# Kernel tuning notes

Measured on AMD Instinct MI355X. Metric: run time of the kernel, lower is better.

The kernel has to match this reference:

```python
"""Two-layer hybrid autoregressive decoder trunk with post-LN DeepNorm residuals.
Layer 0 (even): one combined input projection feeds two parallel head groups:
  A = multi-scale causal mean pooling (PoolFormer style, windows 2/4/8/16, pool(x) - x)
  B = multi-scale retention (RetNet, chunkwise recurrent form, rotary relative phase)
  whose outputs are concatenated into one output projection; then a PEER channel mixer.
Layer 1 (odd): HGRN2 gated linear recurrence with state expansion (chunkwise form),
  then a PEER channel mixer.
Each sub-layer: h <- LayerNorm(alpha * h + sublayer(h)).
Input x: (BATCH, SEQ, D_MODEL) float32. Output: (BATCH, SEQ, D_MODEL).
"""
import jax
import jax.numpy as jnp
from jax import lax

D_MODEL = 1024
BATCH = 8
SEQ = 4096
DEPTH = 2

POOL_WINDOWS = (2, 4, 8, 16)
N_POOL_GROUPS = len(POOL_WINDOWS)
POOL_WIDTH = D_MODEL // 2
POOL_GROUP = POOL_WIDTH // N_POOL_GROUPS
RET_HEADS = 4
RET_QK_DIM = 64
RET_V_DIM = 128
RET_WIDTH = RET_HEADS * RET_V_DIM
RET_CHUNK = 128
ROPE_BASE = 10000.0
AB_SPLITS = (POOL_WIDTH,
             POOL_WIDTH + RET_HEADS * RET_QK_DIM,
             POOL_WIDTH + 2 * RET_HEADS * RET_QK_DIM,
             POOL_WIDTH + 2 * RET_HEADS * RET_QK_DIM + RET_WIDTH)
AB_IN = POOL_WIDTH + 2 * RET_HEADS * RET_QK_DIM + 2 * RET_WIDTH
AB_OUT_IN = POOL_WIDTH + RET_WIDTH
HGRN_HEADS = 8
HGRN_EXPAND = 128
HGRN_FDIM = HGRN_HEADS * HGRN_EXPAND
HGRN_V_DIM = D_MODEL // HGRN_HEADS
HGRN_CHUNK = 32
C_SPLITS = (HGRN_FDIM, 2 * HGRN_FDIM, 2 * HGRN_FDIM + D_MODEL)
C_IN = 2 * HGRN_FDIM + 2 * D_MODEL
PEER_HEADS = 8
PEER_NKEYS = 128
PEER_EXPERTS = PEER_NKEYS * PEER_NKEYS
PEER_KEY_DIM = 256
PEER_HALF = PEER_KEY_DIM // 2
PEER_TOPK = 16
PEER_BLOCK = 128
DN_ALPHA = (2 * DEPTH) ** 0.25
DN_BETA = (8 * DEPTH) ** -0.25
LN_EPS = 1e-5
N_EVEN = (DEPTH + 1) // 2
N_ODD = DEPTH // 2


def layer_norm(x, g, b):
    xf = x.astype(jnp.float32)
    mu = xf.mean(-1, keepdims=True)
    var = jnp.square(xf - mu).mean(-1, keepdims=True)
    return ((xf - mu) * lax.rsqrt(var + LN_EPS) * g + b).astype(x.dtype)


def head_layernorm(o, g):
    B_, S_, H, d = o.shape
    mu = o.mean(-1, keepdims=True)
    var = jnp.square(o - mu).mean(-1, keepdims=True)
    return ((o - mu) * lax.rsqrt(var + LN_EPS)).reshape(B_, S_, H * d) * g


def head_rmsnorm(o, g):
    B_, S_, H, d = o.shape
    y = o * lax.rsqrt(jnp.square(o).mean(-1, keepdims=True) + LN_EPS)
    return y.reshape(B_, S_, H * d) * g


def to_chunks(t, chunk, heads):
    B_, S_ = t.shape[0], t.shape[1]
    t = t.astype(jnp.float32).reshape(B_, S_ // chunk, chunk, heads, -1)
    return t.transpose(1, 0, 3, 2, 4)


def from_chunks(t):
    N, B_, H, C, d = t.shape
    return t.transpose(1, 0, 3, 2, 4).reshape(B_, N * C, H, d)


def pool_mixer(u, pool_w, pool_scale):
    B_, S_, _ = u.shape
    ug = u.astype(jnp.float32).reshape(B_, S_, N_POOL_GROUPS, POOL_GROUP)
    count = jnp.arange(1, S_ + 1, dtype=jnp.float32)
    outs = []
    for gi, w in enumerate(POOL_WINDOWS):
        xg = ug[:, :, gi]
        cs = jnp.cumsum(xg, axis=1)
        lagged = jnp.pad(cs, ((0, 0), (w, 0), (0, 0)))[:, :S_]
        mean = (cs - lagged) / jnp.minimum(count, float(w))[None, :, None]
        outs.append(mean - xg)
    p = jnp.stack(outs, axis=2).astype(u.dtype)
    y = jnp.einsum('bsgc,gcd->bsgd', p, pool_w).reshape(B_, S_, POOL_WIDTH)
    return y * pool_scale


def rotary(x, pos):
    half = x.shape[-1] // 2
    inv = 1.0 / (ROPE_BASE ** jnp.linspace(0.0, 1.0, half, dtype=jnp.float32))
    ang = pos[:, None] * inv[None, :]
    cos = jnp.cos(ang)[None, :, None, :]
    sin = jnp.sin(ang)[None, :, None, :]
    xf = x.astype(jnp.float32)
    x1, x2 = xf[..., :half], xf[..., half:]
    return jnp.concatenate([x1 * cos - x2 * sin, x2 * cos + x1 * sin], axis=-1)


def retention(q, k, v):
    C = RET_CHUNK
    H = q.shape[2]
    log_gamma = jnp.log1p(-jnp.exp2(-5.0 - jnp.arange(H, dtype=jnp.float32)))
    idx = jnp.arange(C, dtype=jnp.float32)
    diff = idx[:, None] - idx[None, :]
    dmask = jnp.where(diff >= 0, jnp.exp(log_gamma[:, None, None] * jnp.maximum(diff, 0.0)), 0.0)
    q_decay = jnp.exp(log_gamma[:, None] * (idx[None, :] + 1.0))[None, :, :, None]
    k_decay = jnp.exp(log_gamma[:, None] * (C - 1.0 - idx[None, :]))[None, :, :, None]
    chunk_decay = jnp.exp(log_gamma * C)[None, :, None, None]
    qc, kc, vc = to_chunks(q, C, H), to_chunks(k, C, H), to_chunks(v, C, H)
    scores = jnp.einsum('nbhcd,nbhsd->nbhcs', qc, kc) * dmask
    intra = jnp.einsum('nbhcs,nbhse->nbhce', scores, vc)

    def step(state, inp):
        q_n, k_n, v_n = inp
        cross = jnp.einsum('bhcd,bhde->bhce', q_n, state) * q_decay
        state = state * chunk_decay + jnp.einsum('bhsd,bhse->bhde', k_n * k_decay, v_n)
        return state, cross

    state0 = jnp.zeros((q.shape[0], H, q.shape[3], v.shape[3]), jnp.float32)
    _, cross = lax.scan(step, state0, (qc, kc, vc))
    return from_chunks(intra + cross)


def hgrn2_chunkwise(q, k, v, logf):
    C, H = HGRN_CHUNK, HGRN_HEADS
    qc, kc, vc, lc = (to_chunks(t, C, H) for t in (q, k, v, logf))
    b = jnp.cumsum(lc, axis=3)
    b_last = b[:, :, :, -1:, :]
    q_in = qc * jnp.exp(b)
    k_in = kc * jnp.exp(-b)
    k_out = kc * jnp.exp(b_last - b)
    causal = jnp.tril(jnp.ones((C, C), dtype=bool))
    scores = jnp.where(causal, jnp.einsum('nbhcd,nbhsd->nbhcs', q_in, k_in), 0.0)
    intra = jnp.einsum('nbhcs,nbhse->nbhce', scores, vc)
    chunk_decay = jnp.exp(b_last[:, :, :, 0, :])

    def step(state, inp):
        q_n, k_n, v_n, d_n = inp
        cross = jnp.einsum('bhcd,bhde->bhce', q_n, state)
        state = state * d_n[..., None] + jnp.einsum('bhsd,bhse->bhde', k_n, v_n)
        return state, cross

    state0 = jnp.zeros((q.shape[0], H, HGRN_EXPAND, HGRN_V_DIM), jnp.float32)
    _, cross = lax.scan(step, state0, (q_in, k_out, vc, chunk_decay))
    return from_chunks(intra + cross)


def mixer_ab(x, w_in, pool_w, pool_scale, ret_norm_g, w_out):
    B_, S_, _ = x.shape
    h = x @ w_in
    u, q, k, v, g = jnp.split(h, AB_SPLITS, axis=-1)
    y_a = pool_mixer(u, pool_w, pool_scale)
    pos = jnp.arange(S_, dtype=jnp.float32)
    q = rotary(q.reshape(B_, S_, RET_HEADS, RET_QK_DIM), pos)
    k = rotary(k.reshape(B_, S_, RET_HEADS, RET_QK_DIM), pos) * (RET_QK_DIM ** -0.5)
    o = retention(q, k, v.reshape(B_, S_, RET_HEADS, RET_V_DIM))
    y_b = head_layernorm(o, ret_norm_g) * jax.nn.silu(g.astype(jnp.float32))
    y = jnp.concatenate([y_a.astype(x.dtype), y_b.astype(x.dtype)], axis=-1)
    return y @ w_out


def mixer_c(x, w_in, lower_bound, norm_g, w_out):
    h = x @ w_in
    q, fz, i, g = jnp.split(h, C_SPLITS, axis=-1)
    f = lower_bound + (1.0 - lower_bound) * jax.nn.sigmoid(fz.astype(jnp.float32))
    o = hgrn2_chunkwise(q, 1.0 - f, i, jnp.log(f))
    y = head_rmsnorm(o, norm_g) * jax.nn.silu(g.astype(jnp.float32))
    return y.astype(x.dtype) @ w_out


def peer(x, w_q, sub_keys, u_tab, v_tab):
    B_, S_, D = x.shape
    xb = x.reshape((B_ * S_) // PEER_BLOCK, PEER_BLOCK, D)
    kk = PEER_TOPK * PEER_TOPK

    def block(xt):
        T = xt.shape[0]
        q = (xt @ w_q).reshape(T, PEER_HEADS, 2, PEER_HALF)
        s = jnp.einsum('thpd,hpkd->thpk', q, sub_keys).astype(jnp.float32)
        s_top, i_top = lax.top_k(s, PEER_TOPK)
        cand = (s_top[:, :, 0, :, None] + s_top[:, :, 1, None, :]).reshape(T, PEER_HEADS, kk)
        cand_id = (i_top[:, :, 0, :, None] * PEER_NKEYS + i_top[:, :, 1, None, :]).reshape(T, PEER_HEADS, kk)
        best, pos = lax.top_k(cand, PEER_TOPK)
        eid = jnp.take_along_axis(cand_id, pos, axis=-1)
        gate = jax.nn.softmax(best, axis=-1)
        u_sel = jnp.take(u_tab, eid, axis=0)
        v_sel = jnp.take(v_tab, eid, axis=0)
        act = jax.nn.gelu(jnp.einsum('td,thkd->thk', xt, u_sel).astype(jnp.float32), approximate=False)
        coef = (gate * act).astype(xt.dtype)
        return jnp.einsum('thk,thkd->td', coef, v_sel)

    return lax.map(block, xb).reshape(B_, S_, D)


def setup_inputs(seed: int = 0) -> dict:
    key = jax.random.key(seed)
    ks = jax.random.split(key, 16)

    def nrm(k, shape, scale):
        return jax.random.normal(k, shape, jnp.float32) * scale

    return {
        "x": nrm(ks[0], (BATCH, SEQ, D_MODEL), 1.0),
        "ab_w_in": nrm(ks[1], (N_EVEN, D_MODEL, AB_IN), D_MODEL ** -0.5),
        "pool_w": nrm(ks[2], (N_EVEN, N_POOL_GROUPS, POOL_GROUP, POOL_GROUP), POOL_GROUP ** -0.5),
        "pool_scale": 1.0 + nrm(ks[3], (N_EVEN, POOL_WIDTH), 0.02),
        "ret_norm_g": 1.0 + nrm(ks[4], (N_EVEN, RET_WIDTH), 0.02),
        "ab_w_out": nrm(ks[5], (N_EVEN, AB_OUT_IN, D_MODEL), AB_OUT_IN ** -0.5 * DN_BETA),
        "c_w_in": nrm(ks[6], (N_ODD, D_MODEL, C_IN), D_MODEL ** -0.5),
        "hgrn_lb": nrm(ks[7], (DEPTH, HGRN_FDIM), 0.1),
        "hgrn_norm_g": 1.0 + nrm(ks[8], (N_ODD, HGRN_HEADS * HGRN_V_DIM), 0.02),
        "c_w_out": nrm(ks[9], (N_ODD, D_MODEL, D_MODEL), D_MODEL ** -0.5 * DN_BETA),
        "peer_w_q": nrm(ks[10], (DEPTH, D_MODEL, PEER_HEADS * PEER_KEY_DIM), D_MODEL ** -0.5),
        "peer_sub_keys": nrm(ks[11], (DEPTH, PEER_HEADS, 2, PEER_NKEYS, PEER_HALF), PEER_HALF ** -0.5),
        "peer_u": nrm(ks[12], (DEPTH, PEER_EXPERTS, D_MODEL), D_MODEL ** -0.5),
        "peer_v": nrm(ks[13], (DEPTH, PEER_EXPERTS, D_MODEL), PEER_HEADS ** -0.5 * DN_BETA),
        "ln_g": 1.0 + nrm(ks[14], (DEPTH, 2, D_MODEL), 0.02),
        "ln_b": nrm(ks[15], (DEPTH, 2, D_MODEL), 0.02),
    }


def reference(x, ab_w_in, pool_w, pool_scale, ret_norm_g, ab_w_out, c_w_in, hgrn_lb,
              hgrn_norm_g, c_w_out, peer_w_q, peer_sub_keys, peer_u, peer_v, ln_g, ln_b):
    lb_p = jax.nn.softmax(hgrn_lb.astype(jnp.float32), axis=0)
    lower_bounds = jnp.cumsum(lb_p, axis=0) - lb_p[0]
    h = x
    for layer in range(DEPTH):
        j = layer // 2
        if layer % 2 == 0:
            mix = mixer_ab(h, ab_w_in[j], pool_w[j], pool_scale[j], ret_norm_g[j], ab_w_out[j])
        else:
            mix = mixer_c(h, c_w_in[j], lower_bounds[layer], hgrn_norm_g[j], c_w_out[j])
        h = layer_norm(DN_ALPHA * h + mix.astype(h.dtype), ln_g[layer, 0], ln_b[layer, 0])
        ffn = peer(h, peer_w_q[layer], peer_sub_keys[layer], peer_u[layer], peer_v[layer])
        h = layer_norm(DN_ALPHA * h + ffn.astype(h.dtype), ln_g[layer, 1], ln_b[layer, 1])
    return h
```

## Files before the change

kernel.hip:

```cpp
#include <hip/hip_runtime.h>
#include <cstdio>
#include <cstdint>

#ifndef MK_N_LAUNCHES
#define MK_N_LAUNCHES 1
#endif
#ifdef PROBE_L2
constexpr int NPHASE = 22;
#else
constexpr int NPHASE = 21;
#endif
#ifndef DUP_MASK
#define DUP_MASK 0u
#endif
constexpr int N_LAUNCHES = MK_N_LAUNCHES;

constexpr int BATCH = 8, SEQ = 4096, D = 1024, T = BATCH * SEQ;
constexpr int AB_IN = 2048, C_IN = 4096, NEXP = 16384;
constexpr float LN_EPS = 1e-5f;
constexpr float ALPHA = 1.41421356237309515f;
constexpr int NWAVES = 8, NTHR = 512;

constexpr size_t MiB = 1u << 20;
constexpr size_t WS_CTL = 0, CTL_ZERO_BYTES = 1 * MiB;
// ... 1234 lines not shown
        if (has_next) { ne0 = EID[(size_t)tn * 128 + lane]; ne1 = EID[(size_t)tn * 128 + 64 + lane]; nc0 = COEF[(size_t)tn * 128 + lane]; nc1 = COEF[(size_t)tn * 128 + 64 + lane]; }
        unsigned short xs[16];
#pragma unroll
        for (int r = 0; r < 16; ++r) xs[r] = X[(size_t)t * D + 32 * ((r & 3) + 8 * (r >> 2) + 4 * hh) + n];
        float cm = fmaxf(fabsf(c0), fabsf(c1));
#pragma unroll
        for (int o = 1; o < 64; o <<= 1) cm = fmaxf(cm, __shfl_xor(cm, o));
        unsigned ex = (__float_as_uint(cm) >> 23) & 0xffu; ex = ex < 8u ? 8u : ex;
        const float S = __uint_as_float((261u - ex) << 23), invS = __uint_as_float((ex - 7u) << 23);
        const unsigned wq = (unsigned)__builtin_amdgcn_cvt_pk_fp8_f32(c0 * S, c1 * S, 0, false);
        const int rep0 = (int)((wq & 0xffu) * 0x01010101u), rep1 = (int)(((wq >> 8) & 0xffu) * 0x01010101u);
        f32x16 acc;
#pragma unroll
        for (int r = 0; r < 16; ++r) acc[r] = 0.f;
#pragma unroll
        for (int J = 0; J < 64; ++J) {
            const int ra = __builtin_amdgcn_readlane((J >> 5) ? rep1 : rep0, (2 * J) & 63), rb = __builtin_amdgcn_readlane((J >> 5) ? rep1 : rep0, ((2 * J) & 63) + 1);
            v8i A, B;
            A[0] = (int)ring[J & 15].x; A[1] = (int)ring[J & 15].y; A[2] = (int)ring[J & 15].z; A[3] = (int)ring[J & 15].w; A[4] = 0; A[5] = 0; A[6] = 0; A[7] = 0;
#pragma unroll
            for (int d = 0; d < 4; ++d) { B[d] = ra & (int)mask[d]; B[4 + d] = rb & (int)mask[d]; }
            acc = __builtin_amdgcn_mfma_scale_f32_32x32x64_f8f6f4(A, B, acc, 4, 0, 0, 0x7f7f7f7f, 0, 0x7f7f7f7f);
            if (J + 16 < 64) { VLOADA(J & 15, ((J + 16) >> 5) ? e1 : e0, (2 * (J + 16)) & 63) }
            else { VLOADA(J & 15, ne0, 2 * (J + 16 - 64)) }
            if ((J & 3) == 3) __builtin_amdgcn_sched_barrier(0);
        }
        float z[16]; float sm = 0.f;
#pragma unroll
        for (int r = 0; r < 16; ++r) { const float av = acc[r]; z[r] = ALPHA * bf2f(xs[r]) + av * invS; sm += z[r]; }
        const float mean = wave_sum(sm) * (1.f / D); float s2 = 0.f;
#pragma unroll
        for (int r = 0; r < 16; ++r) { z[r] -= mean; s2 += z[r] * z[r]; }
        const float rstd = 1.f / sqrtf(wave_sum(s2) * (1.f / D) + LN_EPS);
#pragma unroll
        for (int r = 0; r < 16; ++r) { const int col = 32 * ((r & 3) + 8 * (r >> 2) + 4 * hh) + n; const float o = z[r] * rstd * gl[r] + bl[r];
            if (FINAL) Of[(size_t)t * D + col] = o; else Ob[(size_t)t * D + col] = (bf16)f2bf(o); }
        if (!has_next) break;
        t = tn; e0 = ne0; e1 = ne1; c0 = nc0; c1 = nc1;
    }
#undef VLOADA
    }
}

__device__ __forceinline__ void phase_gather_u_mfma(LAS unsigned char* lds, const bf16* X, const int* EID, float* GATE, const unsigned char* U4, const float* DQU, const float* DQV) {
    const int tid = threadIdx.x, lane = tid & 63, wave = __builtin_amdgcn_readfirstlane(tid >> 6);
    const int gw = blockIdx.x * NWAVES + wave, NGW = gridDim.x * NWAVES;
    const int n = lane & 31, hh = lane >> 5;
    LAS unsigned char* rows = lds + wave * 18048;
    LAS unsigned char* x8 = rows + 16896;
    const unsigned laneoff = 16u * (unsigned)n;
    int t = gw;
    if (t < T) {
    int e0 = EID[(size_t)t * 128 + lane], e1 = EID[(size_t)t * 128 + 64 + lane];
    v4u ring[16];
#define ULOADA(slot, ereg, lb, j_) { const int ea_ = __builtin_amdgcn_readlane((ereg), (lb) + 2 * (j_)), eb_ = __builtin_amdgcn_readlane((ereg), (lb) + 2 * (j_) + 1); const int el_ = hh ? eb_ : ea_; \
        ring[slot] = *(const GAS v4u*)(U4 + (((unsigned)el_ << 9) + laneoff)); }
#pragma unroll
    for (int j = 0; j < 16; ++j) ULOADA(j, e0, 0, j)
    for (;;) {
        const int tn = t + NGW; const bool has_next = tn < T;
        int ne0 = e0, ne1 = e1;
        if (has_next) { ne0 = EID[(size_t)tn * 128 + lane]; ne1 = EID[(size_t)tn * 128 + 64 + lane]; }
        const float gt0 = GATE[(size_t)t * 128 + lane], gt1 = GATE[(size_t)t * 128 + 64 + lane];
        const float dqu0 = DQU[e0], dqu1 = DQU[e1], dqv0 = DQV[e0], dqv1 = DQV[e1];
        { const v4u xa = *((const GAS v4u*)(X + (size_t)t * D) + 2 * lane), xb = *((const GAS v4u*)(X + (size_t)t * D) + 2 * lane + 1);
          int w0 = 0, w1 = 0, w2 = 0, w3 = 0;
          w0 = __builtin_amdgcn_cvt_pk_fp8_f32(bflo(xa.x), bfhi(xa.x), w0, false); w0 = __builtin_amdgcn_cvt_pk_fp8_f32(bflo(xa.y), bfhi(xa.y), w0, true);
          w1 = __builtin_amdgcn_cvt_pk_fp8_f32(bflo(xa.z), bfhi(xa.z), w1, false); w1 = __builtin_amdgcn_cvt_pk_fp8_f32(bflo(xa.w), bfhi(xa.w), w1, true);
          w2 = __builtin_amdgcn_cvt_pk_fp8_f32(bflo(xb.x), bfhi(xb.x), w2, false); w2 = __builtin_amdgcn_cvt_pk_fp8_f32(bflo(xb.y), bfhi(xb.y), w2, true);
          w3 = __builtin_amdgcn_cvt_pk_fp8_f32(bflo(xb.z), bfhi(xb.z), w3, false); w3 = __builtin_amdgcn_cvt_pk_fp8_f32(bflo(xb.w), bfhi(xb.w), w3, true);
          *(LAS v4u*)(x8 + 16 * lane) = (v4u){(unsigned)w0, (unsigned)w1, (unsigned)w2, (unsigned)w3}; }
        float act0 = 0.f, act1 = 0.f;
        for (int q = 0; q < 4; ++q) {
#pragma unroll
            for (int j = 0; j < 16; ++j) *(LAS v4u*)(rows + hh * 528 + 16 * n + j * 1056) = ring[j];
            __builtin_amdgcn_sched_barrier(0);
            { const int qn = q + 1;
              const int er = (qn >= 4) ? ne0 : ((qn >> 1) ? e1 : e0); const int lb = (qn >= 4) ? 0 : 32 * (qn & 1);
#pragma unroll
              for (int j = 0; j < 16; ++j) ULOADA(j, er, lb, j) }
            __builtin_amdgcn_sched_barrier(0);
            f32x16 acc;
#pragma unroll
            for (int r = 0; r < 16; ++r) acc[r] = 0.f;
            unsigned xo = 16u * (unsigned)hh; asm volatile("" : "+v"(xo));
#pragma unroll 2
            for (int ks = 0; ks < 16; ++ks) {
                const v4u a4 = *(const LAS v4u*)(rows + n * 528 + 16 * hh + 32 * ks);
                const v4u b0 = *(const LAS v4u*)(x8 + xo + 64 * ks), b1 = *(const LAS v4u*)(x8 + xo + 64 * ks + 32);
                v8i A, B;
                A[0] = (int)a4.x; A[1] = (int)a4.y; A[2] = (int)a4.z; A[3] = (int)a4.w; A[4] = 0; A[5] = 0; A[6] = 0; A[7] = 0;
                B[0] = (int)b0.x; B[1] = (int)b0.y; B[2] = (int)b0.z; B[3] = (int)b0.w; B[4] = (int)b1.x; B[5] = (int)b1.y; B[6] = (int)b1.z; B[7] = (int)b1.w;
                acc = __builtin_amdgcn_mfma_scale_f32_32x32x64_f8f6f4(A, B, acc, 4, 0, 0, 0x7f7f7f7f, 0, 0x7f7f7f7f);
            }
            if (n == 0) {
#pragma unroll
                for (int r = 0; r < 16; ++r) { const float av = acc[r]; *(LAS float*)(x8 + 1024 + 4 * ((r & 3) + 8 * (r >> 2) + 4 * hh)) = av; }
            }
            const float act = *(const LAS float*)(x8 + 1024 + 4 * n);
            if (hh == (q & 1)) { if (q >> 1) act1 = act; else act0 = act; }
        }
        { const float a0 = act0 * dqu0, a1 = act1 * dqu1;
          GATE[(size_t)t * 128 + lane] = gt0 * (0.5f * a0 * (1.f + erff(a0 * 0.70710678118654752f))) * dqv0;
          GATE[(size_t)t * 128 + 64 + lane] = gt1 * (0.5f * a1 * (1.f + erff(a1 * 0.70710678118654752f))) * dqv1; }
        if (!has_next) break;
        t = tn; e0 = ne0; e1 = ne1;
    }
#undef ULOADA
    }
}
__device__ __forceinline__ void phase_hgrn_prep(unsigned char* ws, float* scratch  ) {
    const int tid = threadIdx.x, lane = tid & 63, wave = tid >> 6;
    const int gw = blockIdx.x * NWAVES + wave, NGW = gridDim.x * NWAVES;
    bf16* CQ = (bf16*)(ws + WS_CQ); bf16* CK = (bf16*)(ws + WS_CK); const bf16* CV = (const bf16*)(ws + WS_CV);
    bf16* KOT = (bf16*)scratch; bf16* VT = (bf16*)scratch + (size_t)T * D; float* DEC = (float*)(ws + WS_DEC);
    for (int item = gw; item < 1024 * 8; item += NGW) {
        const int g = item >> 3, h = item & 7; const size_t t0 = (size_t)g * 32;
        float k0[32], k1[32], b0[32], b1[32]; float c0 = 0.f, c1 = 0.f;
#pragma unroll
        for (int s2 = 0; s2 < 32; ++s2) { const size_t o = (t0 + s2) * D + h * 128 + 2 * lane;
            const unsigned kw = *(const GAS unsigned*)(CK + o), qw = *(const GAS unsigned*)(CQ + o);
            const float ka = bflo(kw), kb = bfhi(kw);
            c0 += __logf(1.f - ka); c1 += __logf(1.f - kb);
            k0[s2] = ka; k1[s2] = kb; b0[s2] = c0; b1[s2] = c1;
            *(GAS unsigned*)(CQ + o) = pk2(bflo(qw) * __expf(c0), bfhi(qw) * __expf(c1));
            *(GAS unsigned*)(CK + o) = pk2(ka * __expf(-c0), kb * __expf(-c1)); }
        { GAS v4u* r0 = (GAS v4u*)(KOT + ((size_t)g * 1024 + h * 128 + 2 * lane) * 32);
#pragma unroll
          for (int j = 0; j < 4; ++j) { v4u w;
              w.x = pk2(k0[8 * j + 0] * __expf(c0 - b0[8 * j + 0]), k0[8 * j + 1] * __expf(c0 - b0[8 * j + 1])); w.y = pk2(k0[8 * j + 2] * __expf(c0 - b0[8 * j + 2]), k0[8 * j + 3] * __expf(c0 - b0[8 * j + 3]));
              w.z = pk2(k0[8 * j + 4] * __expf(c0 - b0[8 * j + 4]), k0[8 * j + 5] * __expf(c0 - b0[8 * j + 5])); w.w = pk2(k0[8 * j + 6] * __expf(c0 - b0[8 * j + 6]), k0[8 * j + 7] * __expf(c0 - b0[8 * j + 7]));
              r0[j] = w; }
#pragma unroll
          for (int j = 0; j < 4; ++j) { v4u w;
              w.x = pk2(k1[8 * j + 0] * __expf(c1 - b1[8 * j + 0]), k1[8 * j + 1] * __expf(c1 - b1[8 * j + 1])); w.y = pk2(k1[8 * j + 2] * __expf(c1 - b1[8 * j + 2]), k1[8 * j + 3] * __expf(c1 - b1[8 * j + 3]));
              w.z = pk2(k1[8 * j + 4] * __expf(c1 - b1[8 * j + 4]), k1[8 * j + 5] * __expf(c1 - b1[8 * j + 5])); w.w = pk2(k1[8 * j + 6] * __expf(c1 - b1[8 * j + 6]), k1[8 * j + 7] * __expf(c1 - b1[8 * j + 7]));
              r0[4 + j] = w; } }
        *(GAS v2u*)(DEC + (size_t)g * 1024 + h * 128 + 2 * lane) = (v2u){__float_as_uint(__expf(c0)), __float_as_uint(__expf(c1))};
        { unsigned va[16], vb[16];
#pragma unroll
          for (int j = 0; j < 16; ++j) { const unsigned w0 = *(const GAS unsigned*)(CV + (t0 + 2 * j) * D + h * 128 + 2 * lane), w1 = *(const GAS unsigned*)(CV + (t0 + 2 * j + 1) * D + h * 128 + 2 * lane);
              va[j] = (w0 & 0xffffu) | (w1 << 16); vb[j] = (w0 >> 16) | (w1 & 0xffff0000u); }
          GAS v4u* r0 = (GAS v4u*)(VT + ((size_t)g * 1024 + h * 128 + 2 * lane) * 32);
#pragma unroll
          for (int j = 0; j < 4; ++j) { r0[j] = (v4u){va[4 * j], va[4 * j + 1], va[4 * j + 2], va[4 * j + 3]}; r0[4 + j] = (v4u){vb[4 * j], vb[4 * j + 1], vb[4 * j + 2], vb[4 * j + 3]}; } }
    }
}
__device__ __forceinline__ void phase_hgrn_scan(LAS unsigned char* lds, unsigned char* ws, const float* scratch) {
    const int tid = threadIdx.x, lane = tid & 63, wave = __builtin_amdgcn_readfirstlane(tid >> 6);
    const int c = lane & 31, hh = lane >> 5;
    const bf16* QI = (const bf16*)(ws + WS_CQ); const bf16* KI = (const bf16*)(ws + WS_CK);
    const bf16* KOT = (const bf16*)scratch; const bf16* VT = (const bf16*)scratch + (size_t)T * D; const float* DEC = (const float*)(ws + WS_DEC);
    bf16* O = (bf16*)(ws + WS_O);
    constexpr int BUF = 30720, O_KI = 0, O_QI = 8704, O_KOT = 17408, O_VT = 27648, O_DEC = 30208, O_ST = 3 * BUF, O_P = O_ST + 8704, NPIECE = 1696;
    for (int item = blockIdx.x; item < 256; item += gridDim.x) {
        const int es = item & 3, h = (item >> 2) & 7, b = item >> 5;
        __syncthreads();
        for (int i = tid; i < 8704 / 16; i += NTHR) *(LAS v4u*)(lds + O_ST + i * 16) = (v4u){0u, 0u, 0u, 0u};
        f32x16 S[4];
#pragma unroll
        for (int blk = 0; blk < 4; ++blk)
#pragma unroll
            for (int r = 0; r < 16; ++r) S[blk][r] = 0.f;
        v4u rg[5];
        const int lt = tid - 128;
        auto piece_src = [&](int n, int q) -> const GAS v4u* {
            const size_t gch = (size_t)b * 128 + n, t0 = gch * 32;
            if (q < 512) return (const GAS v4u*)(KI + (t0 + (q >> 4)) * D + h * 128 + 8 * (q & 15));
            if (q < 1024) { const int u = q - 512; return (const GAS v4u*)(QI + (t0 + (u >> 4)) * D + h * 128 + 8 * (u & 15)); }
            if (q < 1536) { const int u = q - 1024; return (const GAS v4u*)(KOT + (gch * 1024 + h * 128 + (u >> 2)) * 32 + 8 * (u & 3)); }
            if (q < 1664) { const int u = q - 1536; return (const GAS v4u*)(VT + (gch * 1024 + h * 128 + es * 32 + (u >> 2)) * 32 + 8 * (u & 3)); }
            return (const GAS v4u*)(DEC + gch * 1024 + h * 128 + 4 * (q - 1664));
        };
        auto piece_dst = [&](int q) -> int {
            if (q < 512) return O_KI + (q >> 4) * 272 + (q & 15) * 16;
            if (q < 1024) { const int u = q - 512; return O_QI + (u >> 4) * 272 + (u & 15) * 16; }
            if (q < 1536) { const int u = q - 1024; return O_KOT + (u >> 2) * 80 + (u & 3) * 16; }
            if (q < 1664) { const int u = q - 1536; return O_VT + (u >> 2) * 80 + (u & 3) * 16; }
            return O_DEC + (q - 1664) * 16;
        };
        auto load_chunk = [&](int n) {
            if (lt >= 0) {
#pragma unroll
                for (int i = 0; i < 5; ++i) { const int q = lt + 384 * i; if (q < NPIECE) rg[i] = *piece_src(n, q); }
            }
        };
        auto store_chunk = [&](int bufi) {
            if (lt >= 0) {
#pragma unroll
                for (int i = 0; i < 5; ++i) { const int q = lt + 384 * i; if (q < NPIECE) *(LAS v4u*)(lds + bufi * BUF + piece_dst(q)) = rg[i]; }
            }
        };
        auto scores = [&](int n) {
            LAS unsigned char* bp = lds + (n % 3) * BUF; LAS unsigned char* pi = lds + O_P + (n & 1) * 2560;
            f32x16 sc;
#pragma unroll
            for (int r = 0; r < 16; ++r) sc[r] = 0.f;
#pragma unroll
            for (int ks = 0; ks < 8; ++ks) { const bf16x8 kf = *(const LAS bf16x8*)(bp + O_KI + c * 272 + (16 * ks + 8 * hh) * 2);
                const bf16x8 qf = *(const LAS bf16x8*)(bp + O_QI + c * 272 + (16 * ks + 8 * hh) * 2);
                sc = __builtin_amdgcn_mfma_f32_32x32x16_bf16(kf, qf, sc, 0, 0, 0); }
#pragma unroll
            for (int g4 = 0; g4 < 4; ++g4) { float m[4];
#pragma unroll
                for (int q = 0; q < 4; ++q) { const float sv = sc[4 * g4 + q]; m[q] = (8 * g4 + 4 * hh + q <= c) ? sv : 0.f; }
                *(LAS v2u*)(pi + c * 80 + (8 * g4 + 4 * hh) * 2) = (v2u){pk2(m[0], m[1]), pk2(m[2], m[3])}; }
        };
        load_chunk(0); store_chunk(0); load_chunk(1); store_chunk(1); load_chunk(2);
        __syncthreads();
        if (wave == 1) scores(0);
        __syncthreads();
        for (int n = 0; n < 128; ++n) {
            if (n + 2 < 128) store_chunk((n + 2) % 3);
            if (n + 3 < 128) load_chunk(n + 3);
            if (wave == 1 && n + 1 < 128) scores(n + 1);
            if (wave == 0) {
                LAS unsigned char* bp = lds + (n % 3) * BUF; LAS unsigned char* pi = lds + O_P + (n & 1) * 2560;
                const size_t t0 = ((size_t)b * 128 + n) * 32;
                bf16x8 vf[2];
                f32x16 o;
#pragma unroll
                for (int r = 0; r < 16; ++r) o[r] = 0.f;
#pragma unroll
                for (int ks = 0; ks < 2; ++ks) { const bf16x8 pf = *(const LAS bf16x8*)(pi + c * 80 + (16 * ks + 8 * hh) * 2);
                    vf[ks] = *(const LAS bf16x8*)(bp + O_VT + c * 80 + (16 * ks + 8 * hh) * 2);
                    o = __builtin_amdgcn_mfma_f32_32x32x16_bf16(pf, vf[ks], o, 0, 0, 0); }
#pragma unroll
                for (int ks = 0; ks < 8; ++ks) { const bf16x8 qf = *(const LAS bf16x8*)(bp + O_QI + c * 272 + (16 * ks + 8 * hh) * 2);
                    const bf16x8 sf = *(const LAS bf16x8*)(lds + O_ST + c * 272 + (16 * ks + 8 * hh) * 2);
                    o = __builtin_amdgcn_mfma_f32_32x32x16_bf16(qf, sf, o, 0, 0, 0); }
#pragma unroll
                for (int r = 0; r < 16; ++r) { const float ov = o[r]; O[(t0 + (r & 3) + 8 * (r >> 2) + 4 * hh) * D + h * 128 + es * 32 + c] = (bf16)f2bf(ov); }
#pragma unroll
                for (int blk = 0; blk < 4; ++blk) {
#pragma unroll
                    for (int g4 = 0; g4 < 4; ++g4) { const f32x4 dv = *(const LAS f32x4*)(bp + O_DEC + (32 * blk + 8 * g4 + 4 * hh) * 4);
                        S[blk][4 * g4 + 0] *= dv.x; S[blk][4 * g4 + 1] *= dv.y; S[blk][4 * g4 + 2] *= dv.z; S[blk][4 * g4 + 3] *= dv.w; }
#pragma unroll
                    for (int ks = 0; ks < 2; ++ks) { const bf16x8 af = *(const LAS bf16x8*)(bp + O_KOT + (32 * blk + c) * 80 + (16 * ks + 8 * hh) * 2);
                        S[blk] = __builtin_amdgcn_mfma_f32_32x32x16_bf16(af, vf[ks], S[blk], 0, 0, 0); }
#pragma unroll
                    for (int g4 = 0; g4 < 4; ++g4) { const float s0 = S[blk][4 * g4 + 0], s1 = S[blk][4 * g4 + 1], s2 = S[blk][4 * g4 + 2], s3 = S[blk][4 * g4 + 3];
                        *(LAS v2u*)(lds + O_ST + c * 272 + (32 * blk + 8 * g4 + 4 * hh) * 2) = (v2u){pk2(s0, s1), pk2(s2, s3)}; }
                }
            }
            __syncthreads();
        }
    }
}
__device__ __forceinline__ void phase_hgrn_norm(const float* norm_g, unsigned char* ws) {
    const int tid = threadIdx.x, lane = tid & 63, wave = tid >> 6;
    const int gw = blockIdx.x * NWAVES + wave, NGW = gridDim.x * NWAVES;
    const bf16* O = (const bf16*)(ws + WS_O); const bf16* CG = (const bf16*)(ws + WS_CG); bf16* Y2 = (bf16*)(ws + WS_Y2);
    for (int t = gw; t < T; t += NGW) {
        const v4u a0 = *((const GAS v4u*)(O + (size_t)t * D) + lane * 2), a1 = *((const GAS v4u*)(O + (size_t)t * D) + lane * 2 + 1);
        const v4u g0 = *((const GAS v4u*)(CG + (size_t)t * D) + lane * 2), g1 = *((const GAS v4u*)(CG + (size_t)t * D) + lane * 2 + 1);
        float o[16], gv[16];
        o[0] = bflo(a0.x); o[1] = bfhi(a0.x); o[2] = bflo(a0.y); o[3] = bfhi(a0.y); o[4] = bflo(a0.z); o[5] = bfhi(a0.z); o[6] = bflo(a0.w); o[7] = bfhi(a0.w);
        o[8] = bflo(a1.x); o[9] = bfhi(a1.x); o[10] = bflo(a1.y); o[11] = bfhi(a1.y); o[12] = bflo(a1.z); o[13] = bfhi(a1.z); o[14] = bflo(a1.w); o[15] = bfhi(a1.w);
        gv[0] = bflo(g0.x); gv[1] = bfhi(g0.x); gv[2] = bflo(g0.y); gv[3] = bfhi(g0.y); gv[4] = bflo(g0.z); gv[5] = bfhi(g0.z); gv[6] = bflo(g0.w); gv[7] = bfhi(g0.w);
        gv[8] = bflo(g1.x); gv[9] = bfhi(g1.x); gv[10] = bflo(g1.y); gv[11] = bfhi(g1.y); gv[12] = bflo(g1.z); gv[13] = bfhi(g1.z); gv[14] = bflo(g1.w); gv[15] = bfhi(g1.w);
        float sq = 0.f;
#pragma unroll
        for (int j = 0; j < 16; ++j) sq += o[j] * o[j];
        sq += __shfl_xor(sq, 1); sq += __shfl_xor(sq, 2); sq += __shfl_xor(sq, 4);
        const float r = 1.f / sqrtf(sq * (1.f / 128.f) + LN_EPS);
        float y[16];
#pragma unroll
        for (int j = 0; j < 16; ++j) { const float sg = gv[j] / (1.f + expf(-gv[j])); y[j] = o[j] * r * norm_g[lane * 16 + j] * sg; }
        v4u w0, w1; w0.x = pk2(y[0], y[1]); w0.y = pk2(y[2], y[3]); w0.z = pk2(y[4], y[5]); w0.w = pk2(y[6], y[7]);
        w1.x = pk2(y[8], y[9]); w1.y = pk2(y[10], y[11]); w1.z = pk2(y[12], y[13]); w1.w = pk2(y[14], y[15]);
        *((GAS v4u*)(Y2 + (size_t)t * D) + lane * 2) = w0; *((GAS v4u*)(Y2 + (size_t)t * D) + lane * 2 + 1) = w1;
    }
}

struct Args { const float* in[16]; float* out; unsigned char* ws; int ph_lo, ph_hi, li, pad; };
__global__ void __launch_bounds__(NTHR, 2) mk_fwd(Args args) {
    extern __shared__ __attribute__((aligned(16))) unsigned char lds_raw[];
    LAS unsigned char* lds = (LAS unsigned char*)lds_raw;
    volatile LAS unsigned* MISC = (volatile LAS unsigned*)(lds + MISC_OFF);
    const int tid = threadIdx.x;
    unsigned char* ws = args.ws;
    gu32* ctl = (gu32*)(ws + WS_CTL);
    if (tid < 32) ((LAS unsigned*)(lds + MISC_OFF))[tid] = 0u;
    __syncthreads();
    XcdBarrier bar; bar.bar = (unsigned*)ctl + CW_BAR; bar.x = 0; bar.st = nullptr;
    if (N_LAUNCHES == 1) bar = xcd_barrier_post((unsigned*)ctl + CW_BAR, MISC + 8);
    const int lo = args.ph_lo, hi = args.ph_hi;
#define IN(k) (lo <= (k) && (k) < hi)
#define SEAM(k) do { if (IN(k) && IN((k) + 1)) xcd_barrier(bar); } while (0)
    const float* const* in = args.in;
    bf16* XB = (bf16*)(ws + WS_XB); bf16* H0 = (bf16*)(ws + WS_H0); bf16* Y = (bf16*)(ws + WS_Y); bf16* H1 = (bf16*)(ws + WS_H1);
    int* EID = (int*)(ws + WS_EID); float* GATE = (float*)(ws + WS_GATE);
    bf16* Z = (bf16*)args.out;

    int ph_ = 0;
#define PH_BEGIN if (lo <= ph_ && ph_ < hi) for (int rep_ = 0; rep_ < 1 + (int)((DUP_MASK >> ph_) & 1u); ++rep_) {
#define PH_END } if (lo <= ph_ && ph_ + 1 < hi) xcd_barrier(bar); ++ph_;
      PH_BEGIN phase_prologue(lds, in, ws); phase_convert_tables(in[12], in[13], ws); PH_END
      PH_BEGIN pg8::Gemm g{XB, (const bf16*)(ws + WS_WABIN), T, AB_IN, D}; pg8::StaticOrder S; S.init(T, AB_IN, (int)gridDim.x, (int)blockIdx.x); pg8::EpiBf16<0> E{H0, AB_IN, nullptr, 0, 0, 1.f};
                     pg8::gemm_phase<pg8::EpiBf16<0>, pg8::StaticOrder, true, true>(lds, g, S, E); PH_END
      PH_BEGIN phase_ret_local(lds, ws); PH_END
      PH_BEGIN phase_ret_prefix(ws); PH_END
      PH_BEGIN phase_ret_out_pool_fast(lds, in, ws); PH_END
      PH_BEGIN pg8::Gemm g{Y, (const bf16*)(ws + WS_WABOUT), T, D, D}; pg8::StaticOrder S; S.init(T, D, (int)gridDim.x, (int)blockIdx.x); pg8::EpiResidF32 E{XB, Z};
                     pg8::gemm_phase<pg8::EpiResidF32, pg8::StaticOrder, true, true>(lds, g, S, E); PH_END
      PH_BEGIN phase_ln(Z, H1, in[14], in[15]); PH_END
      PH_BEGIN pg8::Gemm g{H1, (const bf16*)(ws + WS_WQ), T, 2048, D}; pg8::StaticOrder S; S.init(T, 2048, (int)gridDim.x, (int)blockIdx.x); pg8::EpiBf16<0> E{H0  , 2048, nullptr, 0, 0, 1.f};
                     pg8::gemm_phase<pg8::EpiBf16<0>, pg8::StaticOrder, true, true>(lds, g, S, E); PH_END
      PH_BEGIN phase_topk_fast(lds, H0, (const bf16*)(ws + WS_KEYS), EID, GATE); PH_END
      PH_BEGIN phase_gather_u_mfma(lds, H1, EID, GATE, ws + WS_U8, (const float*)(ws + WS_DQU), (const float*)(ws + WS_DQV)); PH_END
      PH_BEGIN phase_gather_v_mfma<false>(H1, EID, GATE, ws + WS_V8, in[14] + D, in[15] + D, XB  , nullptr); PH_END
#ifdef PROBE_L2
    PH_BEGIN phase_gather_v<false, PROBE_L2>(H1, EID, GATE, ws + WS_V8, in[14] + D, in[15] + D, Y  , nullptr); PH_END
#endif
      PH_BEGIN pg8::Gemm g{XB, (const bf16*)(ws + WS_WCIN), T, C_IN, D}; pg8::StaticOrder S; S.init(T, C_IN, (int)gridDim.x, (int)blockIdx.x);
                      pg8::EpiCInF E2{(bf16*)(ws + WS_CQ), (bf16*)(ws + WS_CK), (bf16*)(ws + WS_CV), (bf16*)(ws + WS_CG), (const float*)(ws + WS_LB)};
                      pg8::gemm_phase<pg8::EpiCInF, pg8::StaticOrder, true, true>(lds, g, S, E2); PH_END
      PH_BEGIN phase_hgrn_prep(ws, args.out); PH_END
      PH_BEGIN phase_hgrn_scan(lds, ws, args.out); PH_END
      PH_BEGIN phase_hgrn_norm(in[8], ws); PH_END
      PH_BEGIN pg8::Gemm g{(const bf16*)(ws + WS_Y2), (const bf16*)(ws + WS_WCOUT), T, D, D}; pg8::StaticOrder S; S.init(T, D, (int)gridDim.x, (int)blockIdx.x); pg8::EpiResidF32 E{XB, Z};
                      pg8::gemm_phase<pg8::EpiResidF32, pg8::StaticOrder, true, true>(lds, g, S, E); PH_END
      PH_BEGIN phase_ln(Z, H1  , in[14] + 2 * D, in[15] + 2 * D); PH_END
      PH_BEGIN pg8::Gemm g{H1, (const bf16*)(ws + WS_WQ) + (size_t)2048 * D, T, 2048, D}; pg8::StaticOrder S; S.init(T, 2048, (int)gridDim.x, (int)blockIdx.x); pg8::EpiBf16<0> E{(bf16*)(ws + WS_Q1), 2048, nullptr, 0, 0, 1.f};
                      pg8::gemm_phase<pg8::EpiBf16<0>, pg8::StaticOrder, true, true>(lds, g, S, E); PH_END
      PH_BEGIN phase_topk_fast(lds, (const bf16*)(ws + WS_Q1), (const bf16*)(ws + WS_KEYS) + (size_t)8 * 2 * 128 * 128, EID, GATE); PH_END
      PH_BEGIN phase_gather_u_mfma(lds, H1, EID, GATE, ws + WS_U8 + (size_t)NEXP * 512, (const float*)(ws + WS_DQU) + NEXP, (const float*)(ws + WS_DQV) + NEXP); PH_END
      PH_BEGIN phase_gather_v_mfma<true>(H1, EID, GATE, ws + WS_V8 + (size_t)NEXP * 512, in[14] + 3 * D, in[15] + 3 * D, nullptr, args.out); PH_END
#undef PH_BEGIN
#undef PH_END
#undef IN
#undef SEAM
}

extern "C" void kernel_launch(void* const* d_in, const int* in_sizes, int n_in, void* d_out, int out_size, void* d_ws, size_t ws_size, hipStream_t stream) {
    static int grid = 0;
    if (grid == 0) {
        if (n_in != 16 || in_sizes[0] != T * D || out_size != T * D || ws_size < WS_END) { fprintf(stderr, "kernel_launch: unexpected problem (n_in %d, in0 %d, out %d, ws %zu); nothing launched\n", n_in, n_in > 0 ? in_sizes[0] : -1, out_size, ws_size); grid = -1; return; }
        int dev = 0, cus = 0;
        if (hipGetDevice(&dev) != hipSuccess || hipDeviceGetAttribute(&cus, hipDeviceAttributeMultiprocessorCount, dev) != hipSuccess) { grid = -1; return; }
        if (hipFuncSetAttribute((const void*)mk_fwd, hipFuncAttributeMaxDynamicSharedMemorySize, LDS_BYTES) != hipSuccess) { fprintf(stderr, "kernel_launch: hipFuncSetAttribute failed\n"); grid = -1; return; }
        (void)hipGetLastError();
        grid = cus;
    }
    if (grid < 0) return;
    if (hipMemsetAsync((char*)d_ws + WS_CTL, 0, CTL_ZERO_BYTES, stream) != hipSuccess) return;
    Args a{};
    for (int i = 0; i < 16; ++i) a.in[i] = (const float*)d_in[i];
    a.out = (float*)d_out; a.ws = (unsigned char*)d_ws;
    for (int li = 0; li < N_LAUNCHES; ++li) {
        a.ph_lo = (N_LAUNCHES == 1) ? 0 : li; a.ph_hi = (N_LAUNCHES == 1) ? NPHASE : li + 1; a.li = li;
        hipLaunchKernelGGL(mk_fwd, dim3(grid), dim3(NTHR), LDS_BYTES, stream, a);
        if (hipPeekAtLastError() != hipSuccess) { fprintf(stderr, "kernel_launch: launch %d failed\n", li); break; }
    }
}
```

Before: 2.557 ms.

## Restructure HGRN scan: staged output via LDS, wave-specialized loads, batched MFMA operands

Reworks the HGRN chunkwise scan phase. Output rows are now staged in an LDS double buffer and written to global memory as packed 16-byte stores by a separate wave, one chunk later, replacing the scattered 2-byte bf16 stores the compute wave made before. Loader waves get fixed, simpler address patterns instead of the generic piece-index lambdas, and work items are remapped across blocks. LDS operand loads are grouped ahead of the MFMA chains behind sched_barriers so latency is hidden. The costs are more LDS use, extra registers for the hoisted fragments, and a trailing store after the loop.

Measured after the change: 2.510 ms. About the same (-1.9%).

```diff
diff --git a/kernel.hip b/kernel.hip
--- a/kernel.hip
+++ b/kernel.hip
@@ -1410,9 +1410,9 @@
     const bf16* QI = (const bf16*)(ws + WS_CQ); const bf16* KI = (const bf16*)(ws + WS_CK);
     const bf16* KOT = (const bf16*)scratch; const bf16* VT = (const bf16*)scratch + (size_t)T * D; const float* DEC = (const float*)(ws + WS_DEC);
     bf16* O = (bf16*)(ws + WS_O);
-    constexpr int BUF = 30720, O_KI = 0, O_QI = 8704, O_KOT = 17408, O_VT = 27648, O_DEC = 30208, O_ST = 3 * BUF, O_P = O_ST + 8704, NPIECE = 1696;
+    constexpr int BUF = 30720, O_KI = 0, O_QI = 8704, O_KOT = 17408, O_VT = 27648, O_DEC = 30208, O_ST = 3 * BUF, O_P = O_ST + 8704, O_OB = O_P + 5120  ;
     for (int item = blockIdx.x; item < 256; item += gridDim.x) {
-        const int es = item & 3, h = (item >> 2) & 7, b = item >> 5;
+        const int pair = (item & 7) * 8 + (item >> 5), es = (item >> 3) & 3, h = pair & 7, b = pair >> 3;
         __syncthreads();
         for (int i = tid; i < 8704 / 16; i += NTHR) *(LAS v4u*)(lds + O_ST + i * 16) = (v4u){0u, 0u, 0u, 0u};
         f32x16 S[4];
@@ -1421,32 +1421,31 @@
 #pragma unroll
             for (int r = 0; r < 16; ++r) S[blk][r] = 0.f;
         v4u rg[5];
-        const int lt = tid - 128;
-        auto piece_src = [&](int n, int q) -> const GAS v4u* {
+        const int lw = wave - 2; const int lane0 = lane;
+        auto load_chunk = [&](int n) {
+            int lane = lane0; asm volatile("" : "+v"(lane));
             const size_t gch = (size_t)b * 128 + n, t0 = gch * 32;
-            if (q < 512) return (const GAS v4u*)(KI + (t0 + (q >> 4)) * D + h * 128 + 8 * (q & 15));
-            if (q < 1024) { const int u = q - 512; return (const GAS v4u*)(QI + (t0 + (u >> 4)) * D + h * 128 + 8 * (u & 15)); }
-            if (q < 1536) { const int u = q - 1024; return (const GAS v4u*)(KOT + (gch * 1024 + h * 128 + (u >> 2)) * 32 + 8 * (u & 3)); }
-            if (q < 1664) { const int u = q - 1536; return (const GAS v4u*)(VT + (gch * 1024 + h * 128 + es * 32 + (u >> 2)) * 32 + 8 * (u & 3)); }
-            return (const GAS v4u*)(DEC + gch * 1024 + h * 128 + 4 * (q - 1664));
-        };
-        auto piece_dst = [&](int q) -> int {
-            if (q < 512) return O_KI + (q >> 4) * 272 + (q & 15) * 16;
-            if (q < 1024) { const int u = q - 512; return O_QI + (u >> 4) * 272 + (u & 15) * 16; }
-            if (q < 1536) { const int u = q - 1024; return O_KOT + (u >> 2) * 80 + (u & 3) * 16; }
-            if (q < 1664) { const int u = q - 1536; return O_VT + (u >> 2) * 80 + (u & 3) * 16; }
-            return O_DEC + (q - 1664) * 16;
-        };
-        auto load_chunk = [&](int n) {
-            if (lt >= 0) {
-#pragma unroll
-                for (int i = 0; i < 5; ++i) { const int q = lt + 384 * i; if (q < NPIECE) rg[i] = *piece_src(n, q); }
+            if (lw >= 0 && lw < 4) { const bf16* src = ((lw < 2) ? KI : QI) + (t0 + (lw & 1) * 16 + (lane >> 4)) * D + h * 128 + 8 * (lane & 15);
+#pragma unroll
+                for (int i = 0; i < 4; ++i) rg[i] = *(const GAS v4u*)(src + (size_t)(4 * i) * D);
+                if (lw == 1 && lane < 32) rg[4] = *(const GAS v4u*)(DEC + gch * 1024 + h * 128 + 4 * lane);
+            } else if (lw >= 4) { const bf16* src = KOT + (gch * 1024 + h * 128 + (lw - 4) * 64 + (lane >> 2)) * 32 + 8 * (lane & 3);
+#pragma unroll
+                for (int i = 0; i < 4; ++i) rg[i] = *(const GAS v4u*)(src + (size_t)(16 * i) * 32);
+                rg[4] = *(const GAS v4u*)(VT + (gch * 1024 + h * 128 + es * 32 + (lw - 4) * 16 + (lane >> 2)) * 32 + 8 * (lane & 3));
             }
         };
         auto store_chunk = [&](int bufi) {
-            if (lt >= 0) {
-#pragma unroll
-                for (int i = 0; i < 5; ++i) { const int q = lt + 384 * i; if (q < NPIECE) *(LAS v4u*)(lds + bufi * BUF + piece_dst(q)) = rg[i]; }
+            int lane = lane0; asm volatile("" : "+v"(lane));
+            LAS unsigned char* bp = lds + bufi * BUF;
+            if (lw >= 0 && lw < 4) { LAS unsigned char* dst = bp + ((lw < 2) ? O_KI : O_QI) + ((lw & 1) * 16 + (lane >> 4)) * 272 + (lane & 15) * 16;
+#pragma unroll
+                for (int i = 0; i < 4; ++i) *(LAS v4u*)(dst + (4 * i) * 272) = rg[i];
+                if (lw == 1 && lane < 32) *(LAS v4u*)(bp + O_DEC + 16 * lane) = rg[4];
+            } else if (lw >= 4) { LAS unsigned char* dst = bp + O_KOT + ((lw - 4) * 64 + (lane >> 2)) * 80 + (lane & 3) * 16;
+#pragma unroll
+                for (int i = 0; i < 4; ++i) *(LAS v4u*)(dst + (16 * i) * 80) = rg[i];
+                *(LAS v4u*)(bp + O_VT + ((lw - 4) * 16 + (lane >> 2)) * 80 + (lane & 3) * 16) = rg[4];
             }
         };
         auto scores = [&](int n) {
@@ -1454,10 +1453,12 @@
             f32x16 sc;
 #pragma unroll
             for (int r = 0; r < 16; ++r) sc[r] = 0.f;
-#pragma unroll
-            for (int ks = 0; ks < 8; ++ks) { const bf16x8 kf = *(const LAS bf16x8*)(bp + O_KI + c * 272 + (16 * ks + 8 * hh) * 2);
-                const bf16x8 qf = *(const LAS bf16x8*)(bp + O_QI + c * 272 + (16 * ks + 8 * hh) * 2);
-                sc = __builtin_amdgcn_mfma_f32_32x32x16_bf16(kf, qf, sc, 0, 0, 0); }
+            bf16x8 kf[8], qf[8];
+#pragma unroll
+            for (int ks = 0; ks < 8; ++ks) { kf[ks] = *(const LAS bf16x8*)(bp + O_KI + c * 272 + (16 * ks + 8 * hh) * 2); qf[ks] = *(const LAS bf16x8*)(bp + O_QI + c * 272 + (16 * ks + 8 * hh) * 2); }
+            __builtin_amdgcn_sched_barrier(0);
+#pragma unroll
+            for (int ks = 0; ks < 8; ++ks) sc = __builtin_amdgcn_mfma_f32_32x32x16_bf16(kf[ks], qf[ks], sc, 0, 0, 0);
 #pragma unroll
             for (int g4 = 0; g4 < 4; ++g4) { float m[4];
 #pragma unroll
@@ -1472,6 +1473,14 @@
             if (n + 2 < 128) store_chunk((n + 2) % 3);
             if (n + 3 < 128) load_chunk(n + 3);
             if (wave == 1 && n + 1 < 128) scores(n + 1);
+            if (wave == 2 && n > 0) {
+                const int row = lane >> 1, half = lane & 1; const LAS f32x4* ob = (const LAS f32x4*)(lds + O_OB + ((n - 1) & 1) * 4096 + row * 128 + half * 64);
+                const f32x4 v0 = ob[0], v1 = ob[1], v2 = ob[2], v3 = ob[3];
+                const size_t tp = ((size_t)b * 128 + (n - 1)) * 32 + row;
+                GAS v4u* op = (GAS v4u*)(O + tp * D + h * 128 + es * 32 + half * 16);
+                op[0] = (v4u){pk2(v0.x, v0.y), pk2(v0.z, v0.w), pk2(v1.x, v1.y), pk2(v1.z, v1.w)};
+                op[1] = (v4u){pk2(v2.x, v2.y), pk2(v2.z, v2.w), pk2(v3.x, v3.y), pk2(v3.z, v3.w)};
+            }
             if (wave == 0) {
                 LAS unsigned char* bp = lds + (n % 3) * BUF; LAS unsigned char* pi = lds + O_P + (n & 1) * 2560;
                 const size_t t0 = ((size_t)b * 128 + n) * 32;
@@ -1479,31 +1488,56 @@
                 f32x16 o;
 #pragma unroll
                 for (int r = 0; r < 16; ++r) o[r] = 0.f;
-#pragma unroll
-                for (int ks = 0; ks < 2; ++ks) { const bf16x8 pf = *(const LAS bf16x8*)(pi + c * 80 + (16 * ks + 8 * hh) * 2);
-                    vf[ks] = *(const LAS bf16x8*)(bp + O_VT + c * 80 + (16 * ks + 8 * hh) * 2);
-                    o = __builtin_amdgcn_mfma_f32_32x32x16_bf16(pf, vf[ks], o, 0, 0, 0); }
-#pragma unroll
-                for (int ks = 0; ks < 8; ++ks) { const bf16x8 qf = *(const LAS bf16x8*)(bp + O_QI + c * 272 + (16 * ks + 8 * hh) * 2);
-                    const bf16x8 sf = *(const LAS bf16x8*)(lds + O_ST + c * 272 + (16 * ks + 8 * hh) * 2);
-                    o = __builtin_amdgcn_mfma_f32_32x32x16_bf16(qf, sf, o, 0, 0, 0); }
-#pragma unroll
-                for (int r = 0; r < 16; ++r) { const float ov = o[r]; O[(t0 + (r & 3) + 8 * (r >> 2) + 4 * hh) * D + h * 128 + es * 32 + c] = (bf16)f2bf(ov); }
-#pragma unroll
-                for (int blk = 0; blk < 4; ++blk) {
-#pragma unroll
-                    for (int g4 = 0; g4 < 4; ++g4) { const f32x4 dv = *(const LAS f32x4*)(bp + O_DEC + (32 * blk + 8 * g4 + 4 * hh) * 4);
-                        S[blk][4 * g4 + 0] *= dv.x; S[blk][4 * g4 + 1] *= dv.y; S[blk][4 * g4 + 2] *= dv.z; S[blk][4 * g4 + 3] *= dv.w; }
-#pragma unroll
-                    for (int ks = 0; ks < 2; ++ks) { const bf16x8 af = *(const LAS bf16x8*)(bp + O_KOT + (32 * blk + c) * 80 + (16 * ks + 8 * hh) * 2);
-                        S[blk] = __builtin_amdgcn_mfma_f32_32x32x16_bf16(af, vf[ks], S[blk], 0, 0, 0); }
+                bf16x8 pf[2], qf[8], sf[8];
+#pragma unroll
+                for (int ks = 0; ks < 2; ++ks) { pf[ks] = *(const LAS bf16x8*)(pi + c * 80 + (16 * ks + 8 * hh) * 2); vf[ks] = *(const LAS bf16x8*)(bp + O_VT + c * 80 + (16 * ks + 8 * hh) * 2); }
+#pragma unroll
+                for (int ks = 0; ks < 8; ++ks) { qf[ks] = *(const LAS bf16x8*)(bp + O_QI + c * 272 + (16 * ks + 8 * hh) * 2); sf[ks] = *(const LAS bf16x8*)(lds + O_ST + c * 272 + (16 * ks + 8 * hh) * 2); }
+                __builtin_amdgcn_sched_barrier(0);
+#pragma unroll
+                for (int ks = 0; ks < 2; ++ks) o = __builtin_amdgcn_mfma_f32_32x32x16_bf16(pf[ks], vf[ks], o, 0, 0, 0);
+#pragma unroll
+                for (int ks = 0; ks < 8; ++ks) o = __builtin_amdgcn_mfma_f32_32x32x16_bf16(qf[ks], sf[ks], o, 0, 0, 0);
+                __builtin_amdgcn_sched_barrier(0);
+#pragma unroll
+                for (int hb = 0; hb < 2; ++hb) {
+                    bf16x8 af[2][2]; f32x16 dvec[2];
+#pragma unroll
+                    for (int bi = 0; bi < 2; ++bi) { const int blk = 2 * hb + bi;
+#pragma unroll
+                        for (int ks = 0; ks < 2; ++ks) af[bi][ks] = *(const LAS bf16x8*)(bp + O_KOT + (32 * blk + c) * 80 + (16 * ks + 8 * hh) * 2);
+#pragma unroll
+                        for (int g4 = 0; g4 < 4; ++g4) { const f32x4 dv = *(const LAS f32x4*)(bp + O_DEC + (32 * blk + 8 * g4 + 4 * hh) * 4);
+                            dvec[bi][4 * g4 + 0] = dv.x; dvec[bi][4 * g4 + 1] = dv.y; dvec[bi][4 * g4 + 2] = dv.z; dvec[bi][4 * g4 + 3] = dv.w; }
+                    }
+                    __builtin_amdgcn_sched_barrier(0);
+#pragma unroll
+                    for (int bi = 0; bi < 2; ++bi) S[2 * hb + bi] = S[2 * hb + bi] * dvec[bi];
+#pragma unroll
+                    for (int ks = 0; ks < 2; ++ks)
+#pragma unroll
+                        for (int bi = 0; bi < 2; ++bi) S[2 * hb + bi] = __builtin_amdgcn_mfma_f32_32x32x16_bf16(af[bi][ks], vf[ks], S[2 * hb + bi], 0, 0, 0);
+                    __builtin_amdgcn_sched_barrier(0);
+                    if (hb == 0) {
+#pragma unroll
+                        for (int r = 0; r < 16; ++r) { const float ov = o[r]; *(LAS float*)(lds + O_OB + (n & 1) * 4096 + ((r & 3) + 8 * (r >> 2) + 4 * hh) * 128 + 4 * c) = ov; }
+                    }
+                }
+                __builtin_amdgcn_sched_barrier(0);
+#pragma unroll
+                for (int blk = 0; blk < 4; ++blk)
 #pragma unroll
                     for (int g4 = 0; g4 < 4; ++g4) { const float s0 = S[blk][4 * g4 + 0], s1 = S[blk][4 * g4 + 1], s2 = S[blk][4 * g4 + 2], s3 = S[blk][4 * g4 + 3];
                         *(LAS v2u*)(lds + O_ST + c * 272 + (32 * blk + 8 * g4 + 4 * hh) * 2) = (v2u){pk2(s0, s1), pk2(s2, s3)}; }
-                }
-            }
-            __syncthreads();
-        }
+            }
+            __syncthreads();
+        }
+        if (wave == 2) { const int row = lane >> 1, half = lane & 1; const LAS f32x4* ob = (const LAS f32x4*)(lds + O_OB + (127 & 1) * 4096 + row * 128 + half * 64);
+            const f32x4 v0 = ob[0], v1 = ob[1], v2 = ob[2], v3 = ob[3];
+            const size_t tp = ((size_t)b * 128 + 127) * 32 + row;
+            GAS v4u* op = (GAS v4u*)(O + tp * D + h * 128 + es * 32 + half * 16);
+            op[0] = (v4u){pk2(v0.x, v0.y), pk2(v0.z, v0.w), pk2(v1.x, v1.y), pk2(v1.z, v1.w)};
+            op[1] = (v4u){pk2(v2.x, v2.y), pk2(v2.z, v2.w), pk2(v3.x, v3.y), pk2(v3.z, v3.w)}; }
     }
 }
 __device__ __forceinline__ void phase_hgrn_norm(const float* norm_g, unsigned char* ws) {
```
